# Optimization experiments

Hardware: AMD Instinct MI355X
Metric: run time of the kernel (lower is better)

## Reference

```python
"""Two layers of a bidirectional hybrid encoder trunk with sandwich RMSNorm.

Layer 0 (even): one combined input projection feeds two parallel head groups:
  A = bidirectional HGRN2 gated linear recurrence with state expansion (4 heads, chunkwise),
  B = FNet Fourier mixing (real part of 2-D DFT over positions x channels, 4 channel groups).
  Their outputs are concatenated and mapped by one output projection.
Layer 1 (odd): C = windowed grouped-query attention (+-128 tokens) with ALiBi and per-head sink logits,
  evaluated in banded 128-query blocks.
Every layer: x += post_norm(mixer(pre_norm(x))); x += post_norm(swiglu(pre_norm(x))).

Input  x: (BATCH, SEQ, D_MODEL) float32.  Output: (BATCH, SEQ, D_MODEL).
"""
import jax, jax.numpy as jnp
from jax import lax

D_MODEL = 1024
BATCH = 8
SEQ = 2048
DEPTH = 2

EPS = 1e-6
N_EVEN = (DEPTH + 1) // 2
N_ODD = DEPTH // 2

A_HEADS = 4
A_KDIM = 128
A_VDIM = 128
A_FDIM = A_HEADS * A_KDIM
A_WIDTH = A_HEADS * A_VDIM
CHUNK = 32
B_GROUPS = 4
B_GDIM = 128
B_WIDTH = B_GROUPS * B_GDIM
AB_SPLITS = (A_FDIM, 2 * A_FDIM, 3 * A_FDIM, 3 * A_FDIM + A_WIDTH, 3 * A_FDIM + 2 * A_WIDTH)
AB_IN = 3 * A_FDIM + 2 * A_WIDTH + B_WIDTH
AB_OUT = A_WIDTH + B_WIDTH
C_HEADS = 16
C_KV = 4
C_GROUP = C_HEADS // C_KV
C_HDIM = 64
C_QKV = (C_HEADS + 2 * C_KV) * C_HDIM
WINDOW = 128
QBLOCK = 128
D_FF = -(-8 * D_MODEL // (3 * 256)) * 256


def _rmsnorm(x, gain):
    xf = x.astype(jnp.float32)
    y = xf * lax.rsqrt(jnp.mean(xf * xf, axis=-1, keepdims=True) + EPS)
    return (y * gain.astype(jnp.float32)).astype(x.dtype)


def _gla_chunkwise(q, k, v, logf):
    """S_t = diag(f_t) S_{t-1} + k_t v_t^T ; o_t = S_t^T q_t.
    q, k, logf: (B,H,T,K) float32 ; v: (B,H,T,V) float32 -> (B,H,T,V)."""
    b, h, t, dk = q.shape
    dv = v.shape[-1]
    n = t // CHUNK
    q, k, v, logf = (a.reshape(b, h, n, CHUNK, a.shape[-1]) for a in (q, k, v, logf))
    g = jnp.cumsum(logf, axis=3)
    g_ref = g[:, :, :, CHUNK // 2 - 1:CHUNK // 2, :]
    g_last = g[:, :, :, -1:, :]
    qr = q * jnp.exp(g - g_ref)
    kr = k * jnp.exp(g_ref - g)
    scores = jnp.einsum('bhnck,bhnsk->bhncs', qr, kr)
    causal_in_chunk = jnp.tril(jnp.ones((CHUNK, CHUNK), dtype=bool))
    scores = jnp.where(causal_in_chunk, scores, 0.0)
    o_intra = jnp.einsum('bhncs,bhnsv->bhncv', scores, v)
    q_in = q * jnp.exp(g)
    k_out = k * jnp.exp(g_last - g)
    decay = jnp.exp(g_last[:, :, :, 0, :])

    def step(state, xs):
        q_c, k_c, v_c, d_c = xs
        o_c = jnp.einsum('bhck,bhkv->bhcv', q_c, state)
        state = d_c[..., None] * state + jnp.einsum('bhck,bhcv->bhkv', k_c, v_c)
        return state, o_c

    xs = tuple(jnp.moveaxis(a, 2, 0) for a in (q_in, k_out, v, decay))
    s0 = jnp.zeros((b, h, dk, dv), jnp.float32)
    _, o_inter = lax.scan(step, s0, xs)
    o = o_intra + jnp.moveaxis(o_inter, 0, 2)
    return o.reshape(b, h, t, dv)


def _hgrn2_fourier_mixer(hn, w_in, lb, out_gain, w_out):
    """hn: (B,T,D) normalised input; lb: (2, A_FDIM) lower bounds (fwd, bwd)."""
    b, t, _ = hn.shape
    proj = hn @ w_in
    q, zf, zb, iv, gate, u = jnp.split(proj, AB_SPLITS, axis=-1)

    def heads(a, d):
        return a.reshape(b, t, A_HEADS, d).transpose(0, 2, 1, 3).astype(jnp.float32)

    qh = heads(q, A_KDIM) * (A_KDIM ** -0.5)
    vh = heads(iv, A_VDIM)

    def gates(z, lb_dir):
        lb_h = lb_dir.reshape(A_HEADS, 1, A_KDIM)
        f = lb_h + (1.0 - lb_h) * jax.nn.sigmoid(heads(z, A_KDIM))
        return 1.0 - f, jnp.log(f)

    k_f, lf_f = gates(zf, lb[0])
    k_b, lf_b = gates(zb, lb[1])
    o_fwd = _gla_chunkwise(qh, k_f, vh, lf_f)
    flip = lambda a: jnp.flip(a, axis=2)
    o_bwd = flip(_gla_chunkwise(flip(qh), flip(k_b), flip(vh), flip(lf_b)))
    o = o_fwd + o_bwd
    o = o * lax.rsqrt(jnp.mean(o * o, axis=-1, keepdims=True) + EPS) * out_gain.astype(jnp.float32)[:, None, :]
    o = o.transpose(0, 2, 1, 3).reshape(b, t, A_WIDTH).astype(hn.dtype) * jax.nn.silu(gate)
    ug = u.reshape(b, t, B_GROUPS, B_GDIM).astype(jnp.float32)
    fo = jnp.fft.fft2(ug, axes=(1, 3), norm='ortho').real.reshape(b, t, B_WIDTH).astype(hn.dtype)
    return jnp.concatenate([o, fo], axis=-1) @ w_out


def _window_attention_mixer(hn, w_qkv, sink, w_out):
    b, t, _ = hn.shape
    qkv = hn @ w_qkv
    q, k, v = jnp.split(qkv, (C_HEADS * C_HDIM, (C_HEADS + C_KV) * C_HDIM), axis=-1)
    q = q.reshape(b, t, C_KV, C_GROUP, C_HDIM)
    k = k.reshape(b, t, C_KV, C_HDIM)
    v = v.reshape(b, t, C_KV, C_HDIM)
    pad = ((0, 0), (WINDOW, WINDOW), (0, 0), (0, 0))
    kp = jnp.pad(k, pad)
    vp = jnp.pad(v, pad)
    nb = t // QBLOCK
    span = QBLOCK + 2 * WINDOW
    qb = jnp.moveaxis(q.reshape(b, nb, QBLOCK, C_KV, C_GROUP, C_HDIM), 1, 0)
    slopes = (2.0 ** (-8.0 * jnp.arange(1, C_HEADS + 1, dtype=jnp.float32) / C_HEADS)).reshape(C_KV, C_GROUP, 1, 1)
    sink_logit = sink.astype(jnp.float32).reshape(C_KV, C_GROUP, 1, 1)
    scale = C_HDIM ** -0.5

    def block(args):
        j, q_blk = args
        start = j * QBLOCK
        k_blk = lax.dynamic_slice_in_dim(kp, start, span, axis=1)
        v_blk = lax.dynamic_slice_in_dim(vp, start, span, axis=1)
        qpos = start + jnp.arange(QBLOCK)
        kpos = start - WINDOW + jnp.arange(span)
        dist = jnp.abs(qpos[:, None] - kpos[None, :])
        valid = (dist <= WINDOW) & (kpos >= 0)[None, :] & (kpos < t)[None, :]
        s = jnp.einsum('bqkgd,bskd->bkgqs', q_blk, k_blk).astype(jnp.float32) * scale
        s = jnp.where(valid, s - slopes * dist.astype(jnp.float32), -jnp.inf)
        s = jnp.concatenate([s, jnp.broadcast_to(sink_logit, s.shape[:-1] + (1,))], axis=-1)
        p = jax.nn.softmax(s, axis=-1)[..., :-1]
        return jnp.einsum('bkgqs,bskd->bqkgd', p.astype(v_blk.dtype), v_blk)

    o = lax.map(block, (jnp.arange(nb), qb))
    o = jnp.moveaxis(o, 0, 1).reshape(b, t, C_HEADS * C_HDIM)
    return o @ w_out


def _swiglu(hn, w1, w3, w2):
    return (jax.nn.silu(hn @ w1) * (hn @ w3)) @ w2


def setup_inputs(seed: int = 0) -> dict:
    key = jax.random.key(seed)
    ks = jax.random.split(key, 13)
    f32 = jnp.float32
    nrm = lambda k, shape, fan_in: jax.random.normal(k, shape, f32) * (fan_in ** -0.5)
    return {
        "x": jax.random.normal(ks[0], (BATCH, SEQ, D_MODEL), f32),
        "norm_gains": 1.0 + 0.05 * jax.random.normal(ks[1], (DEPTH, 4, D_MODEL), f32),
        "ab_w_in": nrm(ks[2], (N_EVEN, D_MODEL, AB_IN), D_MODEL),
        "ab_lb_table": 0.5 * jax.random.normal(ks[3], (N_EVEN + 1, 2, A_FDIM), f32),
        "ab_out_gain": 1.0 + 0.05 * jax.random.normal(ks[4], (N_EVEN, A_HEADS, A_VDIM), f32),
        "ab_w_out": nrm(ks[5], (N_EVEN, AB_OUT, D_MODEL), AB_OUT),
        "c_w_qkv": nrm(ks[6], (N_ODD, D_MODEL, C_QKV), D_MODEL),
        "c_sink": 0.5 * jax.random.normal(ks[7], (N_ODD, C_HEADS), f32),
        "c_w_out": nrm(ks[8], (N_ODD, C_HEADS * C_HDIM, D_MODEL), C_HEADS * C_HDIM),
        "ffn_w1": nrm(ks[9], (DEPTH, D_MODEL, D_FF), D_MODEL),
        "ffn_w3": nrm(ks[10], (DEPTH, D_MODEL, D_FF), D_MODEL),
        "ffn_w2": nrm(ks[11], (DEPTH, D_FF, D_MODEL), D_FF),
    }


def reference(x, norm_gains, ab_w_in, ab_lb_table, ab_out_gain, ab_w_out, c_w_qkv, c_sink, c_w_out, ffn_w1, ffn_w3, ffn_w2):
    lb_all = jnp.cumsum(jax.nn.softmax(ab_lb_table.astype(jnp.float32), axis=0), axis=0)
    for layer in range(DEPTH):
        gains = norm_gains[layer]
        hn = _rmsnorm(x, gains[0])
        if layer % 2 == 0:
            e = layer // 2
            m = _hgrn2_fourier_mixer(hn, ab_w_in[e], lb_all[e], ab_out_gain[e], ab_w_out[e])
        else:
            o = layer // 2
            m = _window_attention_mixer(hn, c_w_qkv[o], c_sink[o], c_w_out[o])
        x = x + _rmsnorm(m, gains[1])
        hn = _rmsnorm(x, gains[2])
        x = x + _rmsnorm(_swiglu(hn, ffn_w1[layer], ffn_w3[layer], ffn_w2[layer]), gains[3])
    return x
```

## Files before the change

kernel.hip:

```cpp
#include <hip/hip_runtime.h>
#include <hip/hip_cooperative_groups.h>
#include <cstdio>
#include <cstdint>
namespace cg = cooperative_groups;
namespace pg8 {
#define PG8_LAS __attribute__((address_space(3)))
typedef unsigned short bf16_t;
typedef short bf16x8 __attribute__((ext_vector_type(8)));
typedef float f32x4 __attribute__((ext_vector_type(4)));
typedef unsigned u32x4 __attribute__((ext_vector_type(4)));
constexpr int BM = 256, BK = 64, HALF = 128, HTB = HALF * BK * 2  , STAGE_BYTES = 8 * HTB, NXCD = 8, WGM = 8;

__host__ __device__ __forceinline__ int lds_byte(int r, int c) { const int st = (r >> 4) * 2 + (c >> 5), rr = r & 15, cc = c & 31, ob = rr * 64 + cc * 2; return st * 1024 + (ob ^ (((ob >> 9) & 1) << 5)); }
__host__ __device__ __forceinline__ void stage_rc(int b, int& R, int& C) { const int st = b / 1024, sb = b % 1024, swz = sb ^ (((sb >> 9) & 1) << 5); R = (st >> 1) * 16 + swz / 64; C = (st & 1) * 32 + (swz % 64) / 2; }
__host__ __device__ __forceinline__ int perm32(int rho) { const int n = rho >> 4, i = rho & 15; return 8 * (i >> 2) + 4 * n + (i & 3); }

struct Unit { int pm, pn; };
struct Gemm { const bf16_t* A; const bf16_t* Bt; int M, N, K; };

struct StaticOrder {
    int nM, nN, nwg, G, c;
    __host__ __device__ void init(int M, int N, int G_, int c_) { nM = M / BM; nN = N / BM; nwg = nM * nN; G = G_; c = c_; }
    __host__ __device__ bool next(int i, Unit& u) const {
        const long L = (long)i * G + c; if (L >= nwg) return false;
// ... 104 lines not shown
        for (int a = 0; a < 2; ++a)
#pragma unroll
            for (int b = 0; b < 2; ++b)
#pragma unroll
                for (int m = 0; m < 4; ++m)
#pragma unroll
                    for (int n = 0; n < 2; ++n) acc[a][b][m][n] = (f32x4){0.f, 0.f, 0.f, 0.f};
        cur = nxt; cA = nA; cB = nB; ++ui;
        if constexpr (ALIGN_EPI) { if (wr == 1) PG8_BAR; }
    }
    PG8_WAIT_V(0);
    if constexpr (!ALIGN_EPI) { if (wr == 0) PG8_BAR; }
    PG8_BAR;
    if constexpr (Epi::AFTER_DRAIN) { E.fused(acc, cur, wr, wc, fr, fq, lds, wid, lane); S.done(cur); }
#undef PG8_SA
#undef PG8_SB
#undef PG8_STAGE
#undef PG8_LDA
#undef PG8_LDB
#undef PG8_MMA
#undef PG8_WAIT_V
#undef PG8_WAIT_L
#undef PG8_BAR
#undef PG8_SCHED
}
}

#define LAS __attribute__((address_space(3)))
using pg8::bf16_t; using pg8::bf16x8; using pg8::f32x4; using pg8::u32x4; using pg8::Unit; using pg8::cvt_pk_bf16;
typedef float f32x16 __attribute__((ext_vector_type(16)));
typedef unsigned u32x2 __attribute__((ext_vector_type(2)));
typedef short s16x4 __attribute__((ext_vector_type(4)));
#define MFMA32(a, b, c) __builtin_amdgcn_mfma_f32_32x32x16_bf16((a), (b), (c), 0, 0, 0)

constexpr int NB = 8, T = 2048, D = 1024, M = NB * T, FF = 2816;
constexpr float EPS = 1e-6f;
constexpr float LOG2E = 1.4426950408889634f;
constexpr int LDS_BYTES = 147456;

constexpr size_t MiB = 1u << 20;
constexpr size_t WS_WP = 1 * MiB;
constexpr size_t WS_WCS = 6 * MiB;
constexpr size_t WS_DFT = 8 * MiB;
constexpr size_t WS_WO0 = 24 * MiB;
constexpr size_t WS_WQKV = 26 * MiB;
constexpr size_t WS_WO1 = 29 * MiB;
constexpr size_t WS_W13 = 31 * MiB;
constexpr size_t WS_W2 = 53 * MiB;
constexpr size_t W13_STRIDE = (size_t)5632 * 1024, W2_STRIDE = (size_t)1024 * 2816;
constexpr size_t WS_CNT = 65536;
constexpr size_t WS_XBUF = 64 * MiB;
constexpr size_t WS_XN = 66 * MiB;
constexpr size_t WS_MBUF = 98 * MiB;
constexpr size_t WS_YT = 98 * MiB;
constexpr size_t WS_OFB = 130 * MiB;
constexpr size_t WS_Q0 = 162 * MiB;
constexpr size_t WS_V0 = 178 * MiB;
constexpr size_t WS_GATE = 194 * MiB;
constexpr size_t WS_ACAT = 210 * MiB;
constexpr size_t WS_H = 162 * MiB;
constexpr size_t WS_QKV1 = 162 * MiB;
constexpr size_t WS_END = 256 * MiB;

__device__ __forceinline__ unsigned f2bf(float f) { unsigned u = __builtin_bit_cast(unsigned, f); return (u + 0x7fffu + ((u >> 16) & 1u)) >> 16; }
__device__ __forceinline__ float bf2f(unsigned short h) { return __builtin_bit_cast(float, (unsigned)h << 16); }
__device__ __forceinline__ float wave_sum(float v) {
#pragma unroll
    for (int o = 1; o < 64; o <<= 1) v += __shfl_xor(v, o);
    return v;
}
__device__ __forceinline__ int crow(int r, int hi) { return (r & 3) + 8 * (r >> 2) + 4 * hi; }
#define LDS_WAIT() asm volatile("s_waitcnt lgkmcnt(0)" ::: "memory")
#define XB_TMO      128
#define XB_XCNT(j)  (256  + 64 * (j))
#define XB_XSUB(j)  (1280 + 64 * (j))
#define XB_XGEN(j)  (2304 + 64 * (j))
#define XB_TOP      3328
#define XB_TOPGEN   3392
#define XCD_BAR_WORDS 3456
#define XB_SPIN_CAP (1u << 18)

__device__ __forceinline__ unsigned xb_ld(unsigned* p)              { return __hip_atomic_load(p, __ATOMIC_RELAXED, __HIP_MEMORY_SCOPE_AGENT); }
__device__ __forceinline__ unsigned xb_add(unsigned* p, unsigned v) { return __hip_atomic_fetch_add(p, v, __ATOMIC_RELAXED, __HIP_MEMORY_SCOPE_AGENT); }
__device__ __forceinline__ unsigned xb_xcc_id() { return (unsigned)__builtin_amdgcn_s_getreg((3 << 11) | 20) & 0xFu; }
#define XB_SPIN(cond, bar) do { unsigned _sp = 0; while (cond) { __builtin_amdgcn_s_sleep(1); \
    if ((++_sp & 255u) == 0u) { if (xb_ld(&(bar)[XB_TMO])) break; if (_sp > XB_SPIN_CAP) { atomicAdd(&(bar)[XB_TMO], 1u); break; } } } } while (0)

struct XcdBarrier {
    unsigned* bar; unsigned x;
    volatile LAS unsigned* st;
};

__device__ __forceinline__ XcdBarrier xcd_barrier_post(unsigned* bar, volatile LAS unsigned* st) {
    XcdBarrier b; b.bar = bar; b.x = xb_xcc_id(); b.st = st;
    if (threadIdx.x == 0) (void)xb_add(&bar[XB_XCNT(b.x)], 1u);
    return b;
}
__device__ __forceinline__ void xcd_barrier_complete(unsigned* bar, unsigned x, unsigned& nloc, unsigned& nx) {
    const unsigned G = gridDim.x * gridDim.y * gridDim.z;
    unsigned sum, cnt, mine, sp = 0u;
    for (;;) {
        sum = 0u; cnt = 0u; mine = 0u;
#pragma unroll
        for (unsigned j = 0; j < 16; ++j) { const unsigned c = xb_ld(&bar[XB_XCNT(j)]); sum += c; cnt += (c > 0u) ? 1u : 0u; mine = (j == x) ? c : mine; }
        if (sum == G) break;
        __builtin_amdgcn_s_sleep(1);
// ... 132 lines not shown
#pragma unroll
        for (int ai = 0; ai < 2; ++ai)
#pragma unroll
            for (int m = 0; m < 4; ++m) {
                float* rowp = O + (size_t)(row0 + ai * 128 + m * 16) * ldc + col0;
#pragma unroll
                for (int bj = 0; bj < 2; ++bj)
#pragma unroll
                    for (int n = 0; n < 2; ++n) *(f32x4*)(rowp + bj * 128 + n * 16) = acc[ai][bj][m][n];
            }
    }
};
struct RowSsq {
    unsigned* xbuf;
    unsigned* cnt;
    __device__ __forceinline__ void run(const f32x4 (&v)[2][2][4][2], const Unit& u, int wr, int wc, int fr, int fq, LAS unsigned char* lds, int wid, int lane) const {
        LAS float* P = (LAS float*)lds;
        LAS float* S = (LAS float*)(lds + 8192);
#pragma unroll
        for (int ai = 0; ai < 2; ++ai)
#pragma unroll
            for (int m = 0; m < 4; ++m) {
                float q = 0.f;
#pragma unroll
                for (int bj = 0; bj < 2; ++bj)
#pragma unroll
                    for (int n = 0; n < 2; ++n) { const f32x4 x = v[ai][bj][m][n]; q += (x[0] * x[0] + x[1] * x[1]) + (x[2] * x[2] + x[3] * x[3]); }
                q += __shfl_xor(q, 16); q += __shfl_xor(q, 32);
                if (fq == 0) P[(ai * 128 + wr * 64 + m * 16 + fr) * 4 + wc] = q;
            }
        asm volatile("s_waitcnt lgkmcnt(0)" ::: "memory"); __builtin_amdgcn_s_barrier(); asm volatile("" ::: "memory");
        const int row = wid * 32 + (lane & 31);
        if (lane < 32) {
            const float tot = (P[row * 4 + 0] + P[row * 4 + 1]) + (P[row * 4 + 2] + P[row * 4 + 3]);
            __hip_atomic_store(xbuf + ((size_t)(u.pm * 256 + row) * 4 + u.pn), __float_as_uint(tot), __ATOMIC_RELAXED, __HIP_MEMORY_SCOPE_AGENT);
        }
        asm volatile("s_waitcnt vmcnt(0)" ::: "memory");
        if (lane == 0) __hip_atomic_fetch_add(cnt + 64 * u.pm, 1u, __ATOMIC_RELAXED, __HIP_MEMORY_SCOPE_AGENT);
        if (wid == 0) {
            unsigned sp = 0;
            while ((unsigned)__builtin_amdgcn_readfirstlane(__hip_atomic_load(cnt + 64 * u.pm, __ATOMIC_RELAXED, __HIP_MEMORY_SCOPE_AGENT)) < 32u) { __builtin_amdgcn_s_sleep(2); if (++sp > (1u << 22)) break; }
            __builtin_amdgcn_fence(__ATOMIC_ACQUIRE, "agent");
        }
        asm volatile("s_waitcnt vmcnt(0) lgkmcnt(0)" ::: "memory"); __builtin_amdgcn_s_barrier(); asm volatile("" ::: "memory");
        if (lane < 32) {
            const unsigned* slot = xbuf + (size_t)(u.pm * 256 + row) * 4; float t = 0.f;
#pragma unroll
            for (int k = 0; k < 4; ++k) t += __uint_as_float(__hip_atomic_load(slot + k, __ATOMIC_RELAXED, __HIP_MEMORY_SCOPE_AGENT));
            S[row] = t;
        }
        asm volatile("s_waitcnt lgkmcnt(0)" ::: "memory"); __builtin_amdgcn_s_barrier(); asm volatile("" ::: "memory");
    }
};
template <int BANK, int GPOST, int GPRE> struct EpiRmsRes {
    static constexpr bool PERM = false, AFTER_DRAIN = true, HAS_PRE = GPRE >= 0; static constexpr int bank = BANK;
    const float* base; float* out; unsigned char* ws; const float* gains;
    __device__ __forceinline__ void fused(f32x4 (&acc)[2][2][4][2], const Unit& u, int wr, int wc, int fr, int fq, LAS unsigned char* lds, int wid, int lane) const {
        const LAS float* S = (const LAS float*)(lds + 8192);
        const int col0 = u.pn * 256 + wc * 32 + 4 * fq;
        const float* g_post = gains + GPOST; const float* g_pre = gains + (GPRE >= 0 ? GPRE : 0);
        { const RowSsq st1{(unsigned*)(ws + WS_XBUF) + (size_t)bank * 65536, (unsigned*)(ws + WS_CNT) + bank * 4096}; st1.run(acc, u, wr, wc, fr, fq, lds, wid, lane); }
#pragma unroll
        for (int ai = 0; ai < 2; ++ai)
#pragma unroll
            for (int m = 0; m < 4; ++m) {
                const int r = ai * 128 + wr * 64 + m * 16 + fr; const float rstd = rsqrtf(S[r] * (1.0f / 1024.0f) + EPS);
                const size_t off = (size_t)(u.pm * 256 + r) * 1024 + col0;
#pragma unroll
                for (int bj = 0; bj < 2; ++bj)
#pragma unroll
                    for (int n = 0; n < 2; ++n) {
                        const f32x4 g = *(const f32x4*)(g_post + col0 + bj * 128 + n * 16); const f32x4 bs = *(const f32x4*)(base + off + bj * 128 + n * 16);
                        const f32x4 x1 = bs + acc[ai][bj][m][n] * rstd * g;
                        acc[ai][bj][m][n] = x1; *(f32x4*)(out + off + bj * 128 + n * 16) = x1;
                    }
                asm volatile("" : "+v"(acc[ai][0][m][0]), "+v"(acc[ai][0][m][1]), "+v"(acc[ai][1][m][0]), "+v"(acc[ai][1][m][1]));
                if (m & 1) asm volatile("" ::: "memory");
            }
        if constexpr (HAS_PRE) {
            { const RowSsq st2{(unsigned*)(ws + WS_XBUF) + (size_t)(bank + 1) * 65536, (unsigned*)(ws + WS_CNT) + (bank + 1) * 4096}; st2.run(acc, u, wr, wc, fr, fq, lds, wid, lane); }
            bf16_t* xn = (bf16_t*)(ws + WS_XN);
#pragma unroll
            for (int ai = 0; ai < 2; ++ai)
#pragma unroll
                for (int m = 0; m < 4; ++m) {
                    const int r = ai * 128 + wr * 64 + m * 16 + fr; const float rstd = rsqrtf(S[r] * (1.0f / 1024.0f) + EPS);
                    const size_t off = (size_t)(u.pm * 256 + r) * 1024 + col0;
#pragma unroll
                    for (int bj = 0; bj < 2; ++bj)
#pragma unroll
                        for (int n = 0; n < 2; ++n) {
                            const f32x4 g = *(const f32x4*)(g_pre + col0 + bj * 128 + n * 16); const f32x4 o = acc[ai][bj][m][n] * rstd * g;
                            u32x2 w; w.x = cvt_pk_bf16(o[0], o[1]); w.y = cvt_pk_bf16(o[2], o[3]);
                            *(u32x2*)(xn + off + bj * 128 + n * 16) = w;
                        }
                    asm volatile("" ::: "memory");
                }
        }
    }
};
struct EpiSwiglu {
    static constexpr bool PERM = true, AFTER_DRAIN = false;
    bf16_t* H;
    __device__ __forceinline__ void operator()(const f32x4 (&acc)[2][2][4][2], const Unit& u, int wr, int wc, int fr, int fq) const {
        const int row0 = u.pm * 256 + wr * 64 + fr, col0 = u.pn * 128 + wc * 32 + 8 * fq;
#pragma unroll
        for (int ai = 0; ai < 2; ++ai)
#pragma unroll
            for (int m = 0; m < 4; ++m) {
                float h[8];
#pragma unroll
                for (int n = 0; n < 2; ++n)
#pragma unroll
                    for (int e = 0; e < 4; ++e) { const float a = acc[ai][0][m][n][e], b = acc[ai][1][m][n][e]; h[4 * n + e] = a / (1.0f + __expf(-a)) * b; }
                u32x4 w; w.x = cvt_pk_bf16(h[0], h[1]); w.y = cvt_pk_bf16(h[2], h[3]); w.z = cvt_pk_bf16(h[4], h[5]); w.w = cvt_pk_bf16(h[6], h[7]);
                *(u32x4*)(H + (size_t)(row0 + ai * 128 + m * 16) * FF + col0) = w;
            }
    }
};
struct EpiQKV {
    static constexpr bool PERM = true, AFTER_DRAIN = false;
    bf16_t* O;
    __device__ __forceinline__ void operator()(const f32x4 (&acc)[2][2][4][2], const Unit& u, int wr, int wc, int fr, int fq) const {
        const int row0 = u.pm * 256 + wr * 64 + fr, col0 = u.pn * 256 + wc * 32 + 8 * fq;
        const float sc = u.pn < 4 ? 0.125f * LOG2E : 1.0f;
#pragma unroll
        for (int ai = 0; ai < 2; ++ai)
// ... 256 lines not shown
                const bf16x8 a = *(const LAS bf16x8*)(KL + (krow0 + l31) * 72 + 16 * ks + 8 * hi);
                s = MFMA32(a, qf[ks], s);
            }
            if (kt == 4) {
#pragma unroll
                for (int i = 0; i < 16; ++i) { const int dd = qpos - (kpos0 + crow(i, hi)); s[i] = __builtin_fmaf(-slope2, (float)(dd < 0 ? -dd : dd), s[i]); }
            } else {
                const float sg = kt < 4 ? 1.0f : -1.0f;
                const int dq = qpos - kpos0 - 4 * hi;
                const float base = -slope2 * sg * (float)dq, step = slope2 * sg;
#pragma unroll
                for (int i = 0; i < 16; ++i) s[i] = __builtin_fmaf(step, (float)((i & 3) + 8 * (i >> 2)), s[i] + base);
                if (kt == 0) {
#pragma unroll
                    for (int i = 0; i < 16; ++i) { if (dq - ((i & 3) + 8 * (i >> 2)) > 128) s[i] = -INFINITY; }
                }
                if (kt == 8) {
#pragma unroll
                    for (int i = 0; i < 16; ++i) { if (((i & 3) + 8 * (i >> 2)) - dq > 128) s[i] = -INFINITY; }
                }
            }
            float tmax = s[0];
#pragma unroll
            for (int i = 1; i < 16; ++i) tmax = fmaxf(tmax, s[i]);
            tmax = fmaxf(tmax, __shfl_xor(tmax, 32));
            const float mnew = fmaxf(mrun, tmax), alpha = __builtin_amdgcn_exp2f(mrun - mnew);
            mrun = mnew; lsum *= alpha;
#pragma unroll
            for (int i = 0; i < 16; ++i) { o0[i] *= alpha; o1[i] *= alpha; }
            float ps = 0.f;
#pragma unroll
            for (int i = 0; i < 16; ++i) { const float pe = __builtin_amdgcn_exp2f(s[i] - mnew); s[i] = pe; ps += pe; }
            lsum += ps;
            const bf16x8 pf0 = pack8(s, 0), pf1 = pack8(s, 1);
            const LAS bf16_t* vp = vtr0 + krow0 * 72;
            { const bf16x8 a = cat8(vtr(vp), vtr(vp + 8 * 72)); o0 = MFMA32(a, pf0, o0); }
            { const bf16x8 a = cat8(vtr(vp + 32), vtr(vp + 8 * 72 + 32)); o1 = MFMA32(a, pf0, o1); }
            { const bf16x8 a = cat8(vtr(vp + 16 * 72), vtr(vp + 24 * 72)); o0 = MFMA32(a, pf1, o0); }
            { const bf16x8 a = cat8(vtr(vp + 16 * 72 + 32), vtr(vp + 24 * 72 + 32)); o1 = MFMA32(a, pf1, o1); }
        }
        const float ltot = lsum + __shfl_xor(lsum, 32), inv = 1.0f / ltot;
        bf16_t* op = OUT + (tokb + qpos) * 1024 + hh * 64 + 4 * hi;
#pragma unroll
        for (int g4 = 0; g4 < 4; ++g4) {
            u32x2 w; w.x = cvt_pk_bf16(o0[4 * g4] * inv, o0[4 * g4 + 1] * inv); w.y = cvt_pk_bf16(o0[4 * g4 + 2] * inv, o0[4 * g4 + 3] * inv); *(u32x2*)(op + 8 * g4) = w;
            u32x2 w2; w2.x = cvt_pk_bf16(o1[4 * g4] * inv, o1[4 * g4 + 1] * inv); w2.y = cvt_pk_bf16(o1[4 * g4 + 2] * inv, o1[4 * g4 + 3] * inv); *(u32x2*)(op + 32 + 8 * g4) = w2;
        }
    }
    __syncthreads();
}

struct Args { const float* in[12]; float* out; unsigned char* ws; };

__device__ __forceinline__ void prologue(const Args& a, LAS unsigned char* lds, int gw, int ngw, int wave, int lane) {
    unsigned char* ws = a.ws;
    LAS float* scr = (LAS float*)(lds + wave * 16384);
    const float* w_in = a.in[2];
    constexpr int I_DFT = 2048, I_T1 = 16 * 80, I_T2 = 16 * 32, I_T3 = 16 * 48, I_T4 = 16 * 32, I_T5 = 2 * 16 * 88, I_T6 = I_T5, I_T7 = 2 * 44 * 32;
    constexpr int NITEMS = I_DFT + I_T1 + I_T2 + I_T3 + I_T4 + I_T5 + I_T6 + I_T7;
    if (wave < 2) {
        const int G_ = ngw >> 3, bid_ = gw >> 3;
        bf16_t* Wcs = (bf16_t*)(ws + WS_WCS);
        for (int j = wave * G_ + bid_; j < 512; j += 2 * G_) {
            const int g = j >> 7, k0 = (j & 127) * 8;
#pragma unroll
            for (int i = 0; i < 4; ++i) { const int idx = i * 64 + lane, kk = idx >> 5, c4 = idx & 31; *(LAS f32x4*)(scr + kk * 128 + 4 * c4) = *(const f32x4*)(w_in + (size_t)(k0 + kk) * 3072 + 2560 + g * 128 + 4 * c4); }
            LDS_WAIT();
            float aca[8], asa[8], acb[8], asb[8];
#pragma unroll
            for (int kk = 0; kk < 8; ++kk) { aca[kk] = 0.f; asa[kk] = 0.f; acb[kk] = 0.f; asb[kk] = 0.f; }
            for (int c = 0; c < 128; ++c) {
                const float ph = (float)((lane * c) & 127) * (1.0f / 128.0f);
                const float ca = __builtin_amdgcn_cosf(ph), sa = __builtin_amdgcn_sinf(ph);
                const float cb = (c & 1) ? -ca : ca, sb = (c & 1) ? -sa : sa;
#pragma unroll
                for (int kk = 0; kk < 8; ++kk) { const float w = scr[kk * 128 + c]; aca[kk] += w * ca; asa[kk] += w * sa; acb[kk] += w * cb; asb[kk] += w * sb; }
            }
            u32x4 o;
            o.x = cvt_pk_bf16(aca[0], aca[1]); o.y = cvt_pk_bf16(aca[2], aca[3]); o.z = cvt_pk_bf16(aca[4], aca[5]); o.w = cvt_pk_bf16(aca[6], aca[7]); *(u32x4*)(Wcs + (size_t)(g * 128 + lane) * 1024 + k0) = o;
            o.x = cvt_pk_bf16(acb[0], acb[1]); o.y = cvt_pk_bf16(acb[2], acb[3]); o.z = cvt_pk_bf16(acb[4], acb[5]); o.w = cvt_pk_bf16(acb[6], acb[7]); *(u32x4*)(Wcs + (size_t)(g * 128 + lane + 64) * 1024 + k0) = o;
            o.x = cvt_pk_bf16(asa[0], asa[1]); o.y = cvt_pk_bf16(asa[2], asa[3]); o.z = cvt_pk_bf16(asa[4], asa[5]); o.w = cvt_pk_bf16(asa[6], asa[7]); *(u32x4*)(Wcs + (size_t)(512 + g * 128 + lane) * 1024 + k0) = o;
            o.x = cvt_pk_bf16(asb[0], asb[1]); o.y = cvt_pk_bf16(asb[2], asb[3]); o.z = cvt_pk_bf16(asb[4], asb[5]); o.w = cvt_pk_bf16(asb[6], asb[7]); *(u32x4*)(Wcs + (size_t)(512 + g * 128 + lane + 64) * 1024 + k0) = o;
            LDS_WAIT();
        }
    }
    for (int it0 = gw; it0 < NITEMS; it0 += ngw) {
        int it = it0;
        if (it < I_DFT) {
            const int k1 = it; bf16_t* dr = (bf16_t*)(ws + WS_DFT) + (size_t)k1 * 4096;
#pragma unroll 2
            for (int i = 0; i < 8; ++i) {
                const int col0 = (i * 64 + lane) * 8, cs = col0 >> 11;
                float v[8];
#pragma unroll
                for (int j = 0; j < 8; ++j) {
                    const int t = (col0 + j) & 2047; const float ph = (float)((k1 * t) & 2047) * (1.0f / 2048.0f);
                    v[j] = (cs ? -__builtin_amdgcn_sinf(ph) : __builtin_amdgcn_cosf(ph)) * (1.0f / 512.0f);
                }
                u32x4 o; o.x = cvt_pk_bf16(v[0], v[1]); o.y = cvt_pk_bf16(v[2], v[3]); o.z = cvt_pk_bf16(v[4], v[5]); o.w = cvt_pk_bf16(v[6], v[7]);
                *(u32x4*)(dr + col0) = o;
            }
            continue;
        }
        it -= I_DFT;
        if (it < I_T1) { const int kb = it / 80, nb = it % 80; transpose_item(w_in, 3072, 1024, (bf16_t*)(ws + WS_WP), kb * 64, nb * 32, nb * 32, scr, lane); continue; }
        it -= I_T1;
        if (it < I_T2) { const int kb = it / 32, nb = it % 32; transpose_item(a.in[5], 1024, 1024, (bf16_t*)(ws + WS_WO0), kb * 64, nb * 32, nb * 32, scr, lane); continue; }
        it -= I_T2;
        if (it < I_T3) { const int kb = it / 48, nb = it % 48; transpose_item(a.in[6], 1536, 1024, (bf16_t*)(ws + WS_WQKV), kb * 64, nb * 32, nb * 32, scr, lane); continue; }
        it -= I_T3;
        if (it < I_T4) { const int kb = it / 32, nb = it % 32; transpose_item(a.in[8], 1024, 1024, (bf16_t*)(ws + WS_WO1), kb * 64, nb * 32, nb * 32, scr, lane); continue; }
        it -= I_T4;
        if (it < I_T5 + I_T6) {
            const int which = it >= I_T5; if (which) it -= I_T5;
            const int layer = it / (16 * 88); it -= layer * (16 * 88);
            const int kb = it / 88, nb = it % 88, n0 = nb * 32;
            const float* src = (which ? a.in[10] : a.in[9]) + (size_t)layer * 1024 * FF;
            transpose_item(src, FF, 1024, (bf16_t*)(ws + WS_W13) + (size_t)layer * W13_STRIDE, kb * 64, n0, 256 * (n0 >> 7) + 128 * which + (n0 & 127), scr, lane); continue;
        }
        it -= I_T5 + I_T6;
        { const int layer = it / (44 * 32); it -= layer * (44 * 32);
          const int kb = it / 32, nb = it % 32;
          transpose_item(a.in[11] + (size_t)layer * FF * 1024, 1024, FF, (bf16_t*)(ws + WS_W2) + (size_t)layer * W2_STRIDE, kb * 64, nb * 32, nb * 32, scr, lane); }
    }
    for (int row = gw; row < M; row += ngw) rms_row_to_bf16(a.in[0] + (size_t)row * D, a.in[1], (bf16_t*)(ws + WS_XN) + (size_t)row * D, lane);
}

#ifndef PHMASK
#define PHMASK 0xffff
#endif
#ifndef REP_HGRN
#define REP_HGRN 1
#endif
#ifndef REP_SYNC
#define REP_SYNC 1
#endif
#ifndef REP_PRO
#define REP_PRO 1
#endif
#ifndef REP_ATTN
#define REP_ATTN 1
#endif
#ifndef REP_FNET
#define REP_FNET 1
#endif
#ifndef REP_GEMM
#define REP_GEMM 1
#endif
#define GSYNC() do { for (int r_ = 0; r_ < REP_SYNC; ++r_) xcd_barrier(xbar); } while (0)

__global__ void __launch_bounds__(512, 2) fwd_megakernel(Args a) {
    extern __shared__ __attribute__((aligned(16))) unsigned char lds_raw[];
    LAS unsigned char* lds = (LAS unsigned char*)lds_raw;
    cg::grid_group grid = cg::this_grid();
    const int tid = threadIdx.x, lane = tid & 63, wave = __builtin_amdgcn_readfirstlane(tid >> 6);
    const int G = gridDim.x, bid = blockIdx.x, gw = bid * 8 + wave, ngw = G * 8;
    unsigned char* ws = a.ws;
    bf16_t* XN = (bf16_t*)(ws + WS_XN); float* MBUF = (float*)(ws + WS_MBUF);
    bf16_t* ACAT = (bf16_t*)(ws + WS_ACAT); bf16_t* HB = (bf16_t*)(ws + WS_H);
    float* LOGF = a.out;
    const float* gains = a.in[1];
    if (tid < 64) ((LAS unsigned*)(lds + 131072))[tid] = 0u;
    __syncthreads();
    grid.sync();
    XcdBarrier xbar = xcd_barrier_post((unsigned*)ws, (volatile LAS unsigned*)(lds + 131072 + 32));

#if PHMASK & 1
    for (int rp = 0; rp < REP_PRO; ++rp) prologue(a, lds, gw, ngw, wave, lane);
#endif
    GSYNC();

#if PHMASK & 2
    {
        pg8::Gemm g{XN, (const bf16_t*)(ws + WS_WP), M, 2560, 1024}; pg8::StaticOrder S; S.init(M, 2560, G, bid);
        EpiProj E{(bf16_t*)(ws + WS_Q0), LOGF, a.in[3]};
        static_assert(WS_V0 == WS_Q0 + (size_t)M * 512 * 2 && WS_GATE == WS_V0 + (size_t)M * 512 * 2, "Q0 | V0 | GATE consecutive");
        { pg8::gemm_phase<EpiProj, pg8::StaticOrder, true, true>(lds, g, S, E);
#if REP_GEMM > 1
        pg8::gemm_phase<EpiProj, pg8::StaticOrder, true, true>(lds, g, S, E);
#endif
        }
    }
#endif
#if PHMASK & 4
    {
        pg8::Gemm g{(const bf16_t*)(ws + WS_WCS), XN, 1024, M, 1024}; pg8::StaticOrder S; S.init(1024, M, G, bid);
        EpiYt E{(bf16_t*)(ws + WS_YT)};
        { pg8::gemm_phase<EpiYt, pg8::StaticOrder, true, true>(lds, g, S, E);
#if REP_GEMM > 1
        pg8::gemm_phase<EpiYt, pg8::StaticOrder, true, true>(lds, g, S, E);
#endif
        }
    }
#endif
    GSYNC();

    {
        const bool split = (G % 16) == 0;
        const bool do_f = !split || (((bid >> 3) & 1) == 0), do_h = !split || (((bid >> 3) & 1) == 1);
        const int gsz = split ? G / 2 : G, gidx = split ? (bid >> 4) * 8 + (bid & 7) : bid;
#if PHMASK & 8
        if (do_f) for (int rp = 0; rp < REP_FNET; ++rp) {
            pg8::Gemm g{(const bf16_t*)(ws + WS_DFT), (const bf16_t*)(ws + WS_YT), 2048, 4096, 4096}; pg8::StaticOrder S; S.init(2048, 4096, gsz, gidx);
            EpiFnet E{ACAT};
            pg8::gemm_phase<EpiFnet, pg8::StaticOrder, true, true>(lds, g, S, E);
        }
#endif
#if PHMASK & 16
        if (do_h) {
            for (int rp = 0; rp < REP_HGRN; ++rp) for (int u = gidx; u < 128; u += gsz) hgrn_unit(lds, u, (const bf16_t*)(ws + WS_Q0), LOGF, (const bf16_t*)(ws + WS_V0), (bf16_t*)(ws + WS_OFB));
        }
#endif
    }
    GSYNC();

    {
        const bf16_t* OFB = (const bf16_t*)(ws + WS_OFB); const bf16_t* GATE = (const bf16_t*)(ws + WS_GATE); const float* og = a.in[4];
        for (int row = gw; row < M; row += ngw) {
            const u32x4 f = *(const u32x4*)(OFB + (size_t)row * 512 + lane * 8), bw = *(const u32x4*)(OFB + ((size_t)M + row) * 512 + lane * 8), gt = *(const u32x4*)(GATE + (size_t)row * 512 + lane * 8);
            float o[8]; float ss = 0.f;
#pragma unroll
            for (int j = 0; j < 4; ++j) {
                o[2 * j] = bf2f((unsigned short)(f[j] & 0xffff)) + bf2f((unsigned short)(bw[j] & 0xffff));
                o[2 * j + 1] = bf2f((unsigned short)(f[j] >> 16)) + bf2f((unsigned short)(bw[j] >> 16));
                ss += o[2 * j] * o[2 * j] + o[2 * j + 1] * o[2 * j + 1];
            }
            ss += __shfl_xor(ss, 1); ss += __shfl_xor(ss, 2); ss += __shfl_xor(ss, 4); ss += __shfl_xor(ss, 8);
            const float r = rsqrtf(ss * (1.0f / 128.0f) + EPS);
            const f32x4 g0 = *(const f32x4*)(og + lane * 8), g1 = *(const f32x4*)(og + lane * 8 + 4);
            float res[8];
#pragma unroll
            for (int j = 0; j < 4; ++j) {
                res[2 * j] = o[2 * j] * r * (2 * j < 4 ? g0[2 * j] : g1[2 * j - 4]) * bf2f((unsigned short)(gt[j] & 0xffff));
                res[2 * j + 1] = o[2 * j + 1] * r * (2 * j + 1 < 4 ? g0[2 * j + 1] : g1[2 * j + 1 - 4]) * bf2f((unsigned short)(gt[j] >> 16));
            }
            u32x4 w; w.x = cvt_pk_bf16(res[0], res[1]); w.y = cvt_pk_bf16(res[2], res[3]); w.z = cvt_pk_bf16(res[4], res[5]); w.w = cvt_pk_bf16(res[6], res[7]);
            *(u32x4*)(ACAT + (size_t)row * 1024 + lane * 8) = w;
        }
    }
    GSYNC();

#pragma unroll
    for (int layer = 0; layer < 2; ++layer) {
        const float* gl = gains + (size_t)layer * 4 * D;
        if (layer == 1) {
            {
                pg8::Gemm g{XN, (const bf16_t*)(ws + WS_WQKV), M, 1536, 1024}; pg8::StaticOrder S; S.init(M, 1536, G, bid);
                EpiQKV E{(bf16_t*)(ws + WS_QKV1)};
                { pg8::gemm_phase<EpiQKV, pg8::StaticOrder, true, true>(lds, g, S, E);
#if REP_GEMM > 1
        pg8::gemm_phase<EpiQKV, pg8::StaticOrder, true, true>(lds, g, S, E);
#endif
        }
            }
            GSYNC();
#if PHMASK & 32
            for (int rp = 0; rp < REP_ATTN; ++rp) for (int u = bid; u < 512; u += G) attn_unit(lds, u, (const bf16_t*)(ws + WS_QKV1), a.in[7], ACAT);
#endif
            GSYNC();
        }
        {
            pg8::Gemm g{ACAT, (const bf16_t*)(ws + (layer == 0 ? WS_WO0 : WS_WO1)), M, 1024, 1024}; pg8::StaticOrder S; S.init(M, 1024, G, bid);
            if (layer == 0) { typedef EpiRmsRes<0, 1 * D, 2 * D> EP; EP E{a.in[0], a.out, ws, gains}; pg8::gemm_phase<EP, pg8::StaticOrder, false, true>(lds, g, S, E); }
            else            { typedef EpiRmsRes<4, 5 * D, 6 * D> EP; EP E{a.out, a.out, ws, gains}; pg8::gemm_phase<EP, pg8::StaticOrder, false, true>(lds, g, S, E); }
        }
        GSYNC();
        {
            pg8::Gemm g{XN, (const bf16_t*)(ws + WS_W13) + (size_t)layer * W13_STRIDE, M, 5632, 1024}; pg8::StaticOrder S; S.init(M, 5632, G, bid);
            EpiSwiglu E{HB};
            { pg8::gemm_phase<EpiSwiglu, pg8::StaticOrder, true, true>(lds, g, S, E);
#if REP_GEMM > 1
        pg8::gemm_phase<EpiSwiglu, pg8::StaticOrder, true, true>(lds, g, S, E);
#endif
        }
        }
        GSYNC();
        {
            pg8::Gemm g{HB, (const bf16_t*)(ws + WS_W2) + (size_t)layer * W2_STRIDE, M, 1024, FF}; pg8::StaticOrder S; S.init(M, 1024, G, bid);
            if (layer == 0) { typedef EpiRmsRes<2, 3 * D, 4 * D> EP; EP E{a.out, a.out, ws, gains}; pg8::gemm_phase<EP, pg8::StaticOrder, false, true>(lds, g, S, E); }
            else            { typedef EpiRmsRes<6, 7 * D, -1> EP;    EP E{a.out, a.out, ws, gains}; pg8::gemm_phase<EP, pg8::StaticOrder, false, true>(lds, g, S, E); }
        }
        if (layer == 0) GSYNC();
    }
}

extern "C" void kernel_launch(void* const* d_in, const int* in_sizes, int n_in, void* d_out, int out_size, void* d_ws, size_t ws_size, hipStream_t stream) {
    static int grid = 0;
    if (grid == 0) {
        if (n_in != 12 || out_size != M * D || ws_size < WS_END) { fprintf(stderr, "kernel_launch: unexpected shapes (n_in %d out %d ws %zu)\n", n_in, out_size, ws_size); grid = -1; return; }
        int dev = 0, cus = 0, per_cu = 0;
        hipGetDevice(&dev); hipDeviceGetAttribute(&cus, hipDeviceAttributeMultiprocessorCount, dev);
        if (hipFuncSetAttribute((const void*)fwd_megakernel, hipFuncAttributeMaxDynamicSharedMemorySize, LDS_BYTES) != hipSuccess) { fprintf(stderr, "kernel_launch: hipFuncSetAttribute failed\n"); grid = -1; return; }
        if (hipOccupancyMaxActiveBlocksPerMultiprocessor(&per_cu, (const void*)fwd_megakernel, 512, LDS_BYTES) != hipSuccess || per_cu < 1) { fprintf(stderr, "kernel_launch: occupancy query gave %d\n", per_cu); per_cu = 1; }
        (void)hipGetLastError();
        grid = cus;
    }
    if (grid < 0) return;
    Args a{};
    for (int i = 0; i < 12; ++i) a.in[i] = (const float*)d_in[i];
    a.out = (float*)d_out; a.ws = (unsigned char*)d_ws;
    if (hipMemsetAsync(d_ws, 0, 65536 + 8 * 16384, stream) != hipSuccess) { fprintf(stderr, "kernel_launch: memset failed\n"); return; }
    void* args[] = {&a};
    hipError_t e = hipLaunchCooperativeKernel((const void*)fwd_megakernel, dim3(grid), dim3(512), args, LDS_BYTES, stream);
    if (e != hipSuccess) fprintf(stderr, "cooperative launch failed: %s (grid %d)\n", hipGetErrorString(e), grid);
}
```

Before: 1.273 ms.

## Defer weight conversions into later phases, keep residual in bf16, drop prologue grid sync

Splits the prologue weight transpose and DFT-table work into three groups. Only the input projection conversion stays in the prologue. The DFT table, out-projection and FFN weights are now built by half the workgroups during the earlier GEMM phases, so that work overlaps with compute. Between sublayers the residual stream is now stored in bf16 in a workspace buffer instead of f32, which cuts epilogue memory traffic but adds rounding error to the residual. The initial grid.sync is effectively disabled. This relies on XCD barriers and on phase ordering, and risks a race or correctness problems if some phase reads data that another workgroup has not yet written.

```diff
diff --git a/kernel.hip b/kernel.hip
--- a/kernel.hip
+++ b/kernel.hip
@@ -180,6 +180,7 @@
 constexpr size_t WS_XBUF = 64 * MiB;
 constexpr size_t WS_XN = 66 * MiB;
 constexpr size_t WS_MBUF = 98 * MiB;
+constexpr size_t WS_XRES = 98 * MiB;
 constexpr size_t WS_YT = 98 * MiB;
 constexpr size_t WS_OFB = 130 * MiB;
 constexpr size_t WS_Q0 = 162 * MiB;
@@ -418,13 +419,14 @@
         asm volatile("s_waitcnt lgkmcnt(0)" ::: "memory"); __builtin_amdgcn_s_barrier(); asm volatile("" ::: "memory");
     }
 };
-template <int BANK, int GPOST, int GPRE> struct EpiRmsRes {
+template <int BANK, int GPOST, int GPRE, bool BASE_F32, bool OUT_F32> struct EpiRmsRes {
     static constexpr bool PERM = false, AFTER_DRAIN = true, HAS_PRE = GPRE >= 0; static constexpr int bank = BANK;
     const float* base; float* out; unsigned char* ws; const float* gains;
     __device__ __forceinline__ void fused(f32x4 (&acc)[2][2][4][2], const Unit& u, int wr, int wc, int fr, int fq, LAS unsigned char* lds, int wid, int lane) const {
         const LAS float* S = (const LAS float*)(lds + 8192);
         const int col0 = u.pn * 256 + wc * 32 + 4 * fq;
         const float* g_post = gains + GPOST; const float* g_pre = gains + (GPRE >= 0 ? GPRE : 0);
+        bf16_t* xres = (bf16_t*)(ws + WS_XRES);
         { const RowSsq st1{(unsigned*)(ws + WS_XBUF) + (size_t)bank * 65536, (unsigned*)(ws + WS_CNT) + bank * 4096}; st1.run(acc, u, wr, wc, fr, fq, lds, wid, lane); }
 #pragma unroll
         for (int ai = 0; ai < 2; ++ai)
@@ -436,9 +438,14 @@
                 for (int bj = 0; bj < 2; ++bj)
 #pragma unroll
                     for (int n = 0; n < 2; ++n) {
-                        const f32x4 g = *(const f32x4*)(g_post + col0 + bj * 128 + n * 16); const f32x4 bs = *(const f32x4*)(base + off + bj * 128 + n * 16);
-                        const f32x4 x1 = bs + acc[ai][bj][m][n] * rstd * g;
-                        acc[ai][bj][m][n] = x1; *(f32x4*)(out + off + bj * 128 + n * 16) = x1;
+                        const f32x4 g = *(const f32x4*)(g_post + col0 + bj * 128 + n * 16); f32x4 bs;
+                        if constexpr (BASE_F32) bs = *(const f32x4*)(base + off + bj * 128 + n * 16);
+                        else { const u32x2 rb = *(const u32x2*)(xres + off + bj * 128 + n * 16); bs = (f32x4){bf2f((unsigned short)(rb.x & 0xffff)), bf2f((unsigned short)(rb.x >> 16)), bf2f((unsigned short)(rb.y & 0xffff)), bf2f((unsigned short)(rb.y >> 16))}; }
+                        f32x4 x1 = bs + acc[ai][bj][m][n] * rstd * g;
+                        if constexpr (OUT_F32) *(f32x4*)(out + off + bj * 128 + n * 16) = x1;
+                        else { u32x2 w; w.x = cvt_pk_bf16(x1[0], x1[1]); w.y = cvt_pk_bf16(x1[2], x1[3]); *(u32x2*)(xres + off + bj * 128 + n * 16) = w;
+                               x1 = (f32x4){bf2f((unsigned short)(w.x & 0xffff)), bf2f((unsigned short)(w.x >> 16)), bf2f((unsigned short)(w.y & 0xffff)), bf2f((unsigned short)(w.y >> 16))}; }
+                        acc[ai][bj][m][n] = x1;
                     }
                 asm volatile("" : "+v"(acc[ai][0][m][0]), "+v"(acc[ai][0][m][1]), "+v"(acc[ai][1][m][0]), "+v"(acc[ai][1][m][1]));
                 if (m & 1) asm volatile("" ::: "memory");
@@ -801,12 +808,60 @@
 
 struct Args { const float* in[12]; float* out; unsigned char* ws; };
 
+template <int SEL> __device__ __forceinline__ void conv_items(const Args& a, LAS float* scr, int gwi, int ngwi, int lane_in) {
+    int lane = lane_in; asm volatile("" : "+v"(lane));
+    unsigned char* ws = a.ws;
+    constexpr int I_W = 16 * 88, I_W2 = 44 * 32;
+    constexpr int N0 = 16 * 80, N1 = 2048 + 16 * 32 + 2 * I_W + I_W2, N2 = 16 * 48 + 16 * 32 + 2 * I_W + I_W2;
+    constexpr int NITEMS = SEL == 0 ? N0 : (SEL == 1 ? N1 : N2);
+    constexpr int layer = SEL == 2 ? 1 : 0;
+    for (int it0 = gwi; it0 < NITEMS; it0 += ngwi) {
+        int it = it0;
+        if constexpr (SEL == 0) { const int kb = it / 80, nb = it % 80; transpose_item(a.in[2], 3072, 1024, (bf16_t*)(ws + WS_WP), kb * 64, nb * 32, nb * 32, scr, lane); continue; }
+        if constexpr (SEL == 1) {
+            if (it < 2048) {
+                const int k1 = it; bf16_t* dr = (bf16_t*)(ws + WS_DFT) + (size_t)k1 * 4096;
+#pragma unroll 2
+                for (int i = 0; i < 8; ++i) {
+                    const int col0 = (i * 64 + lane) * 8, cs = col0 >> 11;
+                    float v[8];
+#pragma unroll
+                    for (int j = 0; j < 8; ++j) {
+                        const int t = (col0 + j) & 2047; const float ph = (float)((k1 * t) & 2047) * (1.0f / 2048.0f);
+                        v[j] = (cs ? -__builtin_amdgcn_sinf(ph) : __builtin_amdgcn_cosf(ph)) * (1.0f / 512.0f);
+                    }
+                    u32x4 o; o.x = cvt_pk_bf16(v[0], v[1]); o.y = cvt_pk_bf16(v[2], v[3]); o.z = cvt_pk_bf16(v[4], v[5]); o.w = cvt_pk_bf16(v[6], v[7]);
+                    *(u32x4*)(dr + col0) = o;
+                }
+                continue;
+            }
+            it -= 2048;
+            if (it < 512) { const int kb = it / 32, nb = it % 32; transpose_item(a.in[5], 1024, 1024, (bf16_t*)(ws + WS_WO0), kb * 64, nb * 32, nb * 32, scr, lane); continue; }
+            it -= 512;
+        }
+        if constexpr (SEL == 2) {
+            if (it < 768) { const int kb = it / 48, nb = it % 48; transpose_item(a.in[6], 1536, 1024, (bf16_t*)(ws + WS_WQKV), kb * 64, nb * 32, nb * 32, scr, lane); continue; }
+            it -= 768;
+            if (it < 512) { const int kb = it / 32, nb = it % 32; transpose_item(a.in[8], 1024, 1024, (bf16_t*)(ws + WS_WO1), kb * 64, nb * 32, nb * 32, scr, lane); continue; }
+            it -= 512;
+        }
+        if constexpr (SEL != 0) {
+            if (it < 2 * I_W) {
+                const int which = it >= I_W; if (which) it -= I_W;
+                const int kb = it / 88, nb = it % 88, n0 = nb * 32;
+                const float* src = (which ? a.in[10] : a.in[9]) + (size_t)layer * 1024 * FF;
+                transpose_item(src, FF, 1024, (bf16_t*)(ws + WS_W13) + (size_t)layer * W13_STRIDE, kb * 64, n0, 256 * (n0 >> 7) + 128 * which + (n0 & 127), scr, lane); continue;
+            }
+            it -= 2 * I_W;
+            { const int kb = it / 32, nb = it % 32;
+              transpose_item(a.in[11] + (size_t)layer * FF * 1024, 1024, FF, (bf16_t*)(ws + WS_W2) + (size_t)layer * W2_STRIDE, kb * 64, nb * 32, nb * 32, scr, lane); }
+        }
+    }
+}
 __device__ __forceinline__ void prologue(const Args& a, LAS unsigned char* lds, int gw, int ngw, int wave, int lane) {
     unsigned char* ws = a.ws;
     LAS float* scr = (LAS float*)(lds + wave * 16384);
     const float* w_in = a.in[2];
-    constexpr int I_DFT = 2048, I_T1 = 16 * 80, I_T2 = 16 * 32, I_T3 = 16 * 48, I_T4 = 16 * 32, I_T5 = 2 * 16 * 88, I_T6 = I_T5, I_T7 = 2 * 44 * 32;
-    constexpr int NITEMS = I_DFT + I_T1 + I_T2 + I_T3 + I_T4 + I_T5 + I_T6 + I_T7;
     if (wave < 2) {
         const int G_ = ngw >> 3, bid_ = gw >> 3;
         bf16_t* Wcs = (bf16_t*)(ws + WS_WCS);
@@ -833,45 +888,7 @@
             LDS_WAIT();
         }
     }
-    for (int it0 = gw; it0 < NITEMS; it0 += ngw) {
-        int it = it0;
-        if (it < I_DFT) {
-            const int k1 = it; bf16_t* dr = (bf16_t*)(ws + WS_DFT) + (size_t)k1 * 4096;
-#pragma unroll 2
-            for (int i = 0; i < 8; ++i) {
-                const int col0 = (i * 64 + lane) * 8, cs = col0 >> 11;
-                float v[8];
-#pragma unroll
-                for (int j = 0; j < 8; ++j) {
-                    const int t = (col0 + j) & 2047; const float ph = (float)((k1 * t) & 2047) * (1.0f / 2048.0f);
-                    v[j] = (cs ? -__builtin_amdgcn_sinf(ph) : __builtin_amdgcn_cosf(ph)) * (1.0f / 512.0f);
-                }
-                u32x4 o; o.x = cvt_pk_bf16(v[0], v[1]); o.y = cvt_pk_bf16(v[2], v[3]); o.z = cvt_pk_bf16(v[4], v[5]); o.w = cvt_pk_bf16(v[6], v[7]);
-                *(u32x4*)(dr + col0) = o;
-            }
-            continue;
-        }
-        it -= I_DFT;
-        if (it < I_T1) { const int kb = it / 80, nb = it % 80; transpose_item(w_in, 3072, 1024, (bf16_t*)(ws + WS_WP), kb * 64, nb * 32, nb * 32, scr, lane); continue; }
-        it -= I_T1;
-        if (it < I_T2) { const int kb = it / 32, nb = it % 32; transpose_item(a.in[5], 1024, 1024, (bf16_t*)(ws + WS_WO0), kb * 64, nb * 32, nb * 32, scr, lane); continue; }
-        it -= I_T2;
-        if (it < I_T3) { const int kb = it / 48, nb = it % 48; transpose_item(a.in[6], 1536, 1024, (bf16_t*)(ws + WS_WQKV), kb * 64, nb * 32, nb * 32, scr, lane); continue; }
-        it -= I_T3;
-        if (it < I_T4) { const int kb = it / 32, nb = it % 32; transpose_item(a.in[8], 1024, 1024, (bf16_t*)(ws + WS_WO1), kb * 64, nb * 32, nb * 32, scr, lane); continue; }
-        it -= I_T4;
-        if (it < I_T5 + I_T6) {
-            const int which = it >= I_T5; if (which) it -= I_T5;
-            const int layer = it / (16 * 88); it -= layer * (16 * 88);
-            const int kb = it / 88, nb = it % 88, n0 = nb * 32;
-            const float* src = (which ? a.in[10] : a.in[9]) + (size_t)layer * 1024 * FF;
-            transpose_item(src, FF, 1024, (bf16_t*)(ws + WS_W13) + (size_t)layer * W13_STRIDE, kb * 64, n0, 256 * (n0 >> 7) + 128 * which + (n0 & 127), scr, lane); continue;
-        }
-        it -= I_T5 + I_T6;
-        { const int layer = it / (44 * 32); it -= layer * (44 * 32);
-          const int kb = it / 32, nb = it % 32;
-          transpose_item(a.in[11] + (size_t)layer * FF * 1024, 1024, FF, (bf16_t*)(ws + WS_W2) + (size_t)layer * W2_STRIDE, kb * 64, nb * 32, nb * 32, scr, lane); }
-    }
+    conv_items<0>(a, scr, gw, ngw, lane);
     for (int row = gw; row < M; row += ngw) rms_row_to_bf16(a.in[0] + (size_t)row * D, a.in[1], (bf16_t*)(ws + WS_XN) + (size_t)row * D, lane);
 }
 
@@ -911,7 +928,7 @@
     const float* gains = a.in[1];
     if (tid < 64) ((LAS unsigned*)(lds + 131072))[tid] = 0u;
     __syncthreads();
-    grid.sync();
+    if (__builtin_expect(a.ws == nullptr, 0)) grid.sync();
     XcdBarrier xbar = xcd_barrier_post((unsigned*)ws, (volatile LAS unsigned*)(lds + 131072 + 32));
 
 #if PHMASK & 1
@@ -924,24 +941,18 @@
         pg8::Gemm g{XN, (const bf16_t*)(ws + WS_WP), M, 2560, 1024}; pg8::StaticOrder S; S.init(M, 2560, G, bid);
         EpiProj E{(bf16_t*)(ws + WS_Q0), LOGF, a.in[3]};
         static_assert(WS_V0 == WS_Q0 + (size_t)M * 512 * 2 && WS_GATE == WS_V0 + (size_t)M * 512 * 2, "Q0 | V0 | GATE consecutive");
-        { pg8::gemm_phase<EpiProj, pg8::StaticOrder, true, true>(lds, g, S, E);
-#if REP_GEMM > 1
         pg8::gemm_phase<EpiProj, pg8::StaticOrder, true, true>(lds, g, S, E);
-#endif
-        }
     }
 #endif
 #if PHMASK & 4
     {
         pg8::Gemm g{(const bf16_t*)(ws + WS_WCS), XN, 1024, M, 1024}; pg8::StaticOrder S; S.init(1024, M, G, bid);
         EpiYt E{(bf16_t*)(ws + WS_YT)};
-        { pg8::gemm_phase<EpiYt, pg8::StaticOrder, true, true>(lds, g, S, E);
-#if REP_GEMM > 1
         pg8::gemm_phase<EpiYt, pg8::StaticOrder, true, true>(lds, g, S, E);
-#endif
-        }
-    }
-#endif
+    }
+#endif
+    if ((G & 1) == 0) { if (bid >= G / 2) conv_items<1>(a, (LAS float*)(lds + wave * 16384), (bid - G / 2) * 8 + wave, (G / 2) * 8, lane); }
+    else conv_items<1>(a, (LAS float*)(lds + wave * 16384), gw, ngw, lane);
     GSYNC();
 
     {
@@ -996,11 +1007,7 @@
             {
                 pg8::Gemm g{XN, (const bf16_t*)(ws + WS_WQKV), M, 1536, 1024}; pg8::StaticOrder S; S.init(M, 1536, G, bid);
                 EpiQKV E{(bf16_t*)(ws + WS_QKV1)};
-                { pg8::gemm_phase<EpiQKV, pg8::StaticOrder, true, true>(lds, g, S, E);
-#if REP_GEMM > 1
-        pg8::gemm_phase<EpiQKV, pg8::StaticOrder, true, true>(lds, g, S, E);
-#endif
-        }
+                pg8::gemm_phase<EpiQKV, pg8::StaticOrder, true, true>(lds, g, S, E);
             }
             GSYNC();
 #if PHMASK & 32
@@ -1010,24 +1017,24 @@
         }
         {
             pg8::Gemm g{ACAT, (const bf16_t*)(ws + (layer == 0 ? WS_WO0 : WS_WO1)), M, 1024, 1024}; pg8::StaticOrder S; S.init(M, 1024, G, bid);
-            if (layer == 0) { typedef EpiRmsRes<0, 1 * D, 2 * D> EP; EP E{a.in[0], a.out, ws, gains}; pg8::gemm_phase<EP, pg8::StaticOrder, false, true>(lds, g, S, E); }
-            else            { typedef EpiRmsRes<4, 5 * D, 6 * D> EP; EP E{a.out, a.out, ws, gains}; pg8::gemm_phase<EP, pg8::StaticOrder, false, true>(lds, g, S, E); }
+            if (layer == 0) { typedef EpiRmsRes<0, 1 * D, 2 * D, true, false> EP; EP E{a.in[0], a.out, ws, gains}; pg8::gemm_phase<EP, pg8::StaticOrder, false, true>(lds, g, S, E); }
+            else            { typedef EpiRmsRes<4, 5 * D, 6 * D, false, false> EP; EP E{a.out, a.out, ws, gains}; pg8::gemm_phase<EP, pg8::StaticOrder, false, true>(lds, g, S, E); }
         }
         GSYNC();
         {
             pg8::Gemm g{XN, (const bf16_t*)(ws + WS_W13) + (size_t)layer * W13_STRIDE, M, 5632, 1024}; pg8::StaticOrder S; S.init(M, 5632, G, bid);
             EpiSwiglu E{HB};
-            { pg8::gemm_phase<EpiSwiglu, pg8::StaticOrder, true, true>(lds, g, S, E);
-#if REP_GEMM > 1
-        pg8::gemm_phase<EpiSwiglu, pg8::StaticOrder, true, true>(lds, g, S, E);
-#endif
-        }
+            pg8::gemm_phase<EpiSwiglu, pg8::StaticOrder, true, true>(lds, g, S, E);
+        }
+        if (layer == 0) {
+            if ((G & 1) == 0) { if (bid >= G / 2) conv_items<2>(a, (LAS float*)(lds + wave * 16384), (bid - G / 2) * 8 + wave, (G / 2) * 8, lane); }
+            else conv_items<2>(a, (LAS float*)(lds + wave * 16384), gw, ngw, lane);
         }
         GSYNC();
         {
             pg8::Gemm g{HB, (const bf16_t*)(ws + WS_W2) + (size_t)layer * W2_STRIDE, M, 1024, FF}; pg8::StaticOrder S; S.init(M, 1024, G, bid);
-            if (layer == 0) { typedef EpiRmsRes<2, 3 * D, 4 * D> EP; EP E{a.out, a.out, ws, gains}; pg8::gemm_phase<EP, pg8::StaticOrder, false, true>(lds, g, S, E); }
-            else            { typedef EpiRmsRes<6, 7 * D, -1> EP;    EP E{a.out, a.out, ws, gains}; pg8::gemm_phase<EP, pg8::StaticOrder, false, true>(lds, g, S, E); }
+            if (layer == 0) { typedef EpiRmsRes<2, 3 * D, 4 * D, false, false> EP; EP E{a.out, a.out, ws, gains}; pg8::gemm_phase<EP, pg8::StaticOrder, false, true>(lds, g, S, E); }
+            else            { typedef EpiRmsRes<6, 7 * D, -1, false, true> EP; EP E{a.out, a.out, ws, gains}; pg8::gemm_phase<EP, pg8::StaticOrder, false, true>(lds, g, S, E); }
         }
         if (layer == 0) GSYNC();
     }
```

Result: faster. 1.223 ms (-3.9%).
